# Kernel tuning notes

Measured on AMD Instinct MI355X. Metric: run time of the kernel, lower is better.

The kernel has to match this reference:

```python
"""Hybrid chunk-causal streaming-encoder trunk (Griffin-style gated parallel merge).

Each of the DEPTH layers does the following:
  h = RMSNorm(x)
  one combined input projection h @ w_in, whose columns are split into
    A: short gated conv   (B, C, xin; 512 each, 8 channel groups of 64)
    B: gMLP spatial gate  (u | v; 512 each, 4 head groups of 128 channels, 128-position blocks)
    C: diff attention     (q, k: 4 heads x 2 x 64; v: 4 heads x 128)
    D: S5 diagonal SSM    (512 channels = 32 groups of 16, 64-dim complex state per group)
    gates: 4 x D_MODEL    (one per-channel sigmoid gate per branch)
  merged = sum_b sigmoid(gate_b) * (y_b @ w_br[b]);  x = x + merged @ w_o
  x = x + SwiGLU(RMSNorm(x))
Finally RMSNorm(x).
Every mixer is chunk-causal: frame t reads only its own CHUNK-frame chunk and earlier frames.
Inputs: x (BATCH, SEQ, D_MODEL) float32; parameters stacked on a leading DEPTH axis.
Output: (BATCH, SEQ, D_MODEL).
"""
import math
import jax, jax.numpy as jnp
from jax import lax
import numpy as np

D_MODEL = 1024
BATCH = 8
SEQ = 4096
DEPTH = 2

CHUNK = 64
BRANCH_WIDTH = 512
N_BRANCH = 4
CONV_WIDTH = 3
SG_CHUNK = 128
SG_GROUPS = 4
SG_GROUP_DIM = BRANCH_WIDTH // SG_GROUPS
ATT_HEADS = 4
ATT_QK_DIM = 64
ATT_V_DIM = 2 * ATT_QK_DIM
Q_BLOCK = 128
SSM_GROUP = 16
SSM_GROUPS = BRANCH_WIDTH // SSM_GROUP
SSM_STATE = 64
FFN_HIDDEN = -(-8 * D_MODEL // (3 * 256)) * 256

QK_COLS = ATT_HEADS * 2 * ATT_QK_DIM
V_COLS = ATT_HEADS * ATT_V_DIM
SPLIT_SIZES = [BRANCH_WIDTH, BRANCH_WIDTH, BRANCH_WIDTH,
               2 * BRANCH_WIDTH,
               QK_COLS, QK_COLS, V_COLS,
               BRANCH_WIDTH,
               N_BRANCH * D_MODEL]
IN_COLS = sum(SPLIT_SIZES)
SPLIT_POINTS = [int(p) for p in np.cumsum(SPLIT_SIZES)[:-1]]


def rmsnorm(x, g, eps=1e-6):
    xf = x.astype(jnp.float32)
    y = xf * lax.rsqrt(jnp.mean(xf * xf, axis=-1, keepdims=True) + eps)
    return (y * g.astype(jnp.float32)).astype(x.dtype)


def layernorm(x, g, b, eps=1e-5):
    xf = x.astype(jnp.float32)
    mu = jnp.mean(xf, axis=-1, keepdims=True)
    var = jnp.mean(jnp.square(xf - mu), axis=-1, keepdims=True)
    y = (xf - mu) * lax.rsqrt(var + eps)
    return (y * g.astype(jnp.float32) + b.astype(jnp.float32)).astype(x.dtype)


def short_conv_mixer(b_gate, c_gate, xin, conv_w, conv_b):
    '''y = B * causal_depthwise_conv3(C * xin); all (b, s, W).'''
    z = c_gate * xin
    z = lax.conv_general_dilated(
        z, conv_w[:, None, :], window_strides=(1,), padding=[(CONV_WIDTH - 1, 0)],
        dimension_numbers=('NWC', 'WIO', 'NWC'), feature_group_count=BRANCH_WIDTH)
    return b_gate * (z + conv_b)


def spatial_gating_mixer(z, sg_w, sg_b, ln_g, ln_b):
    '''gMLP: u * (W_s norm(v) + b) with per-group lower-triangular 128x128 W_s.'''
    z = jax.nn.gelu(z)
    u, v = jnp.split(z, 2, axis=-1)
    v = layernorm(v, ln_g, ln_b)
    bsz, s, _ = v.shape
    v = v.reshape(bsz, s // SG_CHUNK, SG_CHUNK, SG_GROUPS, SG_GROUP_DIM)
    tri = jnp.tril(jnp.ones((SG_CHUNK, SG_CHUNK), dtype=bool))
    w = jnp.where(tri, sg_w, jnp.zeros_like(sg_w))
    mixed = jnp.einsum('gts,bcsgd->bctgd', w, v) + sg_b.T[:, :, None]
    return u * mixed.reshape(bsz, s, BRANCH_WIDTH)


def diff_attention_mixer(q, k, v, lam_qk, subln_g, lam_init):
    '''Differential attention, block-causal chunk mask, NoPE, swept in 128-query blocks.'''
    bsz, s, _ = q.shape
    q = q.reshape(bsz, s, ATT_HEADS, 2, ATT_QK_DIM)
    k = k.reshape(bsz, s, ATT_HEADS, 2, ATT_QK_DIM)
    v = v.reshape(bsz, s, ATT_HEADS, ATT_V_DIM)
    lf = lam_qk.astype(jnp.float32)
    lam = jnp.exp(jnp.sum(lf[0] * lf[1])) - jnp.exp(jnp.sum(lf[2] * lf[3])) + lam_init
    scale = ATT_QK_DIM ** -0.5
    n_blocks = s // Q_BLOCK
    q_blocks = q.reshape(bsz, n_blocks, Q_BLOCK, ATT_HEADS, 2, ATT_QK_DIM).transpose(1, 0, 2, 3, 4, 5)
    key_chunk = jnp.arange(s) // CHUNK

    def attend(args):
        qb, blk = args
        q_chunk = (blk * Q_BLOCK + jnp.arange(Q_BLOCK)) // CHUNK
        allowed = key_chunk[None, :] <= q_chunk[:, None]
        sc = jnp.einsum('bqhmd,bkhmd->bhmqk', qb, k).astype(jnp.float32) * scale
        sc = jnp.where(allowed, sc, -jnp.inf)
        p = jax.nn.softmax(sc, axis=-1)
        attn = p[:, :, 0] - lam * p[:, :, 1]
        return jnp.einsum('bhqk,bkhd->bqhd', attn.astype(v.dtype), v)

    o = lax.map(attend, (q_blocks, jnp.arange(n_blocks)))
    o = o.transpose(1, 0, 2, 3, 4).reshape(bsz, s, ATT_HEADS, ATT_V_DIM)
    o = rmsnorm(o, subln_g, eps=1e-5) * (1.0 - lam_init)
    return o.reshape(bsz, s, BRANCH_WIDTH)


def _linear_recurrence_combine(earlier, later):
    ar1, ai1, br1, bi1 = earlier
    ar2, ai2, br2, bi2 = later
    return (ar2 * ar1 - ai2 * ai1,
            ar2 * ai1 + ai2 * ar1,
            ar2 * br1 - ai2 * bi1 + br2,
            ar2 * bi1 + ai2 * br1 + bi2)


def s5_mixer(u, a_re, a_im, log_dt, b_re, b_im, c_re, c_im, d_skip, w_glu, b_glu):
    '''S5: per group of 16 channels a 64-dim complex diagonal state (ZOH), associative scan,
    y = Re(C state) + D u, then GELU and GLU.'''
    dtype = u.dtype
    f32 = jnp.float32
    bsz, s, _ = u.shape
    uf = u.astype(f32).reshape(bsz, s, SSM_GROUPS, SSM_GROUP)
    a_re, a_im = a_re.astype(f32), a_im.astype(f32)
    b_re, b_im = b_re.astype(f32), b_im.astype(f32)
    c_re, c_im = c_re.astype(f32), c_im.astype(f32)
    dt = jnp.exp(log_dt.astype(f32))[:, None]
    mag = jnp.exp(dt * a_re)
    ab_re = mag * jnp.cos(dt * a_im)
    ab_im = mag * jnp.sin(dt * a_im)
    den = a_re * a_re + a_im * a_im
    nr, ni = ab_re - 1.0, ab_im
    coef_re = (nr * a_re + ni * a_im) / den
    coef_im = (ni * a_re - nr * a_im) / den
    bb_re = coef_re[..., None] * b_re - coef_im[..., None] * b_im
    bb_im = coef_re[..., None] * b_im + coef_im[..., None] * b_re
    bu_re = jnp.einsum('bsgh,gph->bsgp', uf, bb_re)
    bu_im = jnp.einsum('bsgh,gph->bsgp', uf, bb_im)
    a_seq_re = jnp.broadcast_to(ab_re, bu_re.shape)
    a_seq_im = jnp.broadcast_to(ab_im, bu_re.shape)
    _, _, x_re, x_im = lax.associative_scan(
        _linear_recurrence_combine, (a_seq_re, a_seq_im, bu_re, bu_im), axis=1)
    y = jnp.einsum('bsgp,ghp->bsgh', x_re, c_re) - jnp.einsum('bsgp,ghp->bsgh', x_im, c_im)
    y = y.reshape(bsz, s, BRANCH_WIDTH) + d_skip.astype(f32) * uf.reshape(bsz, s, BRANCH_WIDTH)
    y = jax.nn.gelu(y)
    y = y * jax.nn.sigmoid(y @ w_glu.astype(f32) + b_glu.astype(f32))
    return y.astype(dtype)


def setup_inputs(seed: int = 0) -> dict:
    key = jax.random.key(seed)
    ks = jax.random.split(key, 32)
    f32 = jnp.float32
    L, D, W = DEPTH, D_MODEL, BRANCH_WIDTH
    G, P, H = SSM_GROUPS, SSM_STATE, SSM_GROUP

    def nrm(k, shape, scale):
        return jax.random.normal(k, shape, f32) * scale

    n_idx = jnp.arange(P, dtype=f32)
    return {
        'x': nrm(ks[0], (BATCH, SEQ, D), 1.0),
        'g_mix': 1.0 + nrm(ks[1], (L, D), 0.02),
        'w_in': nrm(ks[2], (L, D, IN_COLS), D ** -0.5),
        'conv_w': nrm(ks[3], (L, CONV_WIDTH, W), CONV_WIDTH ** -0.5),
        'conv_b': nrm(ks[4], (L, W), 0.02),
        'sg_w': nrm(ks[5], (L, SG_GROUPS, SG_CHUNK, SG_CHUNK), SG_CHUNK ** -0.5),
        'sg_b': 1.0 + nrm(ks[6], (L, SG_GROUPS, SG_CHUNK), 0.02),
        'sg_ln_g': 1.0 + nrm(ks[7], (L, W), 0.02),
        'sg_ln_b': nrm(ks[8], (L, W), 0.02),
        'lam_qk': nrm(ks[9], (L, 4, ATT_QK_DIM), 0.1),
        'subln_g': 1.0 + nrm(ks[10], (L, ATT_V_DIM), 0.02),
        'ssm_a_re': -0.5 + nrm(ks[11], (L, G, P), 0.01),
        'ssm_a_im': jnp.pi * n_idx + nrm(ks[12], (L, G, P), 0.01),
        'ssm_log_dt': jax.random.uniform(ks[13], (L, G), f32, math.log(1e-3), math.log(1e-1)),
        'ssm_b_re': nrm(ks[14], (L, G, P, H), (2 * H) ** -0.5),
        'ssm_b_im': nrm(ks[15], (L, G, P, H), (2 * H) ** -0.5),
        'ssm_c_re': nrm(ks[16], (L, G, H, P), P ** -0.5),
        'ssm_c_im': nrm(ks[17], (L, G, H, P), P ** -0.5),
        'ssm_d': nrm(ks[18], (L, W), 0.5),
        'w_glu': nrm(ks[19], (L, W, W), W ** -0.5),
        'b_glu': nrm(ks[20], (L, W), 0.02),
        'w_br': nrm(ks[21], (L, N_BRANCH, W, D), W ** -0.5),
        'w_o': nrm(ks[22], (L, D, D), D ** -0.5),
        'g_ffn': 1.0 + nrm(ks[23], (L, D), 0.02),
        'w_ffn_gate': nrm(ks[24], (L, D, FFN_HIDDEN), D ** -0.5),
        'w_ffn_up': nrm(ks[25], (L, D, FFN_HIDDEN), D ** -0.5),
        'w_ffn_down': nrm(ks[26], (L, FFN_HIDDEN, D), FFN_HIDDEN ** -0.5),
        'g_final': 1.0 + nrm(ks[27], (D,), 0.02),
    }


def reference(x, g_mix, w_in, conv_w, conv_b, sg_w, sg_b, sg_ln_g, sg_ln_b, lam_qk, subln_g,
              ssm_a_re, ssm_a_im, ssm_log_dt, ssm_b_re, ssm_b_im, ssm_c_re, ssm_c_im, ssm_d,
              w_glu, b_glu, w_br, w_o, g_ffn, w_ffn_gate, w_ffn_up, w_ffn_down, g_final):
    bsz, s, _ = x.shape
    for l in range(DEPTH):
        lam_init = 0.8 - 0.6 * math.exp(-0.3 * l)
        h = rmsnorm(x, g_mix[l])
        proj = h @ w_in[l]
        a_b, a_c, a_x, b_uv, c_q, c_k, c_v, d_u, gate_logits = jnp.split(proj, SPLIT_POINTS, axis=-1)

        y_a = short_conv_mixer(a_b, a_c, a_x, conv_w[l], conv_b[l])
        y_b = spatial_gating_mixer(b_uv, sg_w[l], sg_b[l], sg_ln_g[l], sg_ln_b[l])
        y_c = diff_attention_mixer(c_q, c_k, c_v, lam_qk[l], subln_g[l], lam_init)
        y_d = s5_mixer(d_u, ssm_a_re[l], ssm_a_im[l], ssm_log_dt[l], ssm_b_re[l], ssm_b_im[l],
                       ssm_c_re[l], ssm_c_im[l], ssm_d[l], w_glu[l], b_glu[l])

        gates = jax.nn.sigmoid(gate_logits).reshape(bsz, s, N_BRANCH, D_MODEL)
        branches = (y_a, y_b, y_c, y_d)
        merged = gates[:, :, 0] * (branches[0] @ w_br[l, 0])
        for n in range(1, N_BRANCH):
            merged = merged + gates[:, :, n] * (branches[n] @ w_br[l, n])
        x = x + merged @ w_o[l]

        h = rmsnorm(x, g_ffn[l])
        x = x + (jax.nn.silu(h @ w_ffn_gate[l]) * (h @ w_ffn_up[l])) @ w_ffn_down[l]
    return rmsnorm(x, g_final)
```

## Files before the change

kernel.hip:

```cpp
#include <hip/hip_runtime.h>
#include <hip/hip_cooperative_groups.h>
#include <cstdio>
#include <cstdint>
#ifndef ONE_LAUNCH
#define ONE_LAUNCH 1
#endif
namespace cg = cooperative_groups;
typedef __bf16 mk_bf16x2_t __attribute__((ext_vector_type(2)));
typedef float mk_f32x2_t __attribute__((ext_vector_type(2)));
__device__ __forceinline__ unsigned mk_pk2(float lo, float hi) { mk_f32x2_t v = {lo, hi}; mk_bf16x2_t b = __builtin_convertvector(v, mk_bf16x2_t); return __builtin_bit_cast(unsigned, b); }
__device__ __forceinline__ float mk_lo(unsigned w) { return __uint_as_float(w << 16); }
__device__ __forceinline__ float mk_hi(unsigned w) { return __uint_as_float(w & 0xffff0000u); }
__device__ __forceinline__ float mk_sigm(float x) { return __builtin_amdgcn_rcpf(1.0f + __expf(-x)); }
__device__ __forceinline__ float mk_gelu(float x) { const float u = 1.5957691216f * (x + 0.044715f * x * x * x); return x * __builtin_amdgcn_rcpf(1.0f + __expf(-u)); }
namespace pg8 {
#define PG8_LAS __attribute__((address_space(3)))
typedef unsigned short bf16_t;
typedef short bf16x8 __attribute__((ext_vector_type(8)));
typedef float f32x4 __attribute__((ext_vector_type(4)));
typedef unsigned u32x4 __attribute__((ext_vector_type(4)));
constexpr int BM = 256, BK = 64, HALF = 128, HTB = HALF * BK * 2  , STAGE_BYTES = 8 * HTB, NXCD = 8, WGM = 8;

__host__ __device__ __forceinline__ int lds_byte(int r, int c) { const int st = (r >> 4) * 2 + (c >> 5), rr = r & 15, cc = c & 31, ob = rr * 64 + cc * 2; return st * 1024 + (ob ^ (((ob >> 9) & 1) << 5)); }
__host__ __device__ __forceinline__ void stage_rc(int b, int& R, int& C) { const int st = b / 1024, sb = b % 1024, swz = sb ^ (((sb >> 9) & 1) << 5); R = (st >> 1) * 16 + swz / 64; C = (st & 1) * 32 + (swz % 64) / 2; }
// ... 382 lines not shown
    constexpr int RS = 1040;
    const int r = lane & 31, half = lane >> 5;
    for (int item = blockIdx.x; item < TOK / 128; item += G) {
        const int tok0 = item * 128;
        { const f32x4 g0 = *(const f32x4*)lng, g1 = *(const f32x4*)(lng + 4), b0 = *(const f32x4*)lnb, b1 = *(const f32x4*)(lnb + 4);
            for (int tt = 0; tt < 16; ++tt) { const int s = wave * 16 + tt;
                f32x4 v0, v1; pg8::unpack8(*(const u32x4*)(BV + (size_t)(tok0 + s) * 512 + lane * 8), v0, v1);
#pragma unroll
                for (int j = 0; j < 4; ++j) { v0[j] = mk_gelu(v0[j]); v1[j] = mk_gelu(v1[j]); }
                const float mean = wave_sum((v0[0] + v0[1]) + (v0[2] + v0[3]) + (v1[0] + v1[1]) + (v1[2] + v1[3])) * (1.0f / 512.0f);
                v0 = v0 - mean; v1 = v1 - mean;
                const float var = wave_sum((v0[0] * v0[0] + v0[1] * v0[1]) + (v0[2] * v0[2] + v0[3] * v0[3]) + (v1[0] * v1[0] + v1[1] * v1[1]) + (v1[2] * v1[2] + v1[3] * v1[3])) * (1.0f / 512.0f);
                const float rstd = rsqrtf(var + 1e-5f);
                v0 = v0 * rstd * g0 + b0; v1 = v1 * rstd * g1 + b1;
                *(LAS u32x4*)(lds + s * RS + lane * 16) = pg8::pack8(v0, v1); } }
        __syncthreads();
        const int g = wave >> 1, dh = wave & 1;
        f32x16 acc[4][2];
#pragma unroll
        for (int a = 0; a < 4; ++a) { acc[a][0] = zero16(); acc[a][1] = zero16(); }
#pragma unroll
        for (int ks = 0; ks < 8; ++ks) {
            bf16x8 Vf[2];
#pragma unroll
            for (int dt = 0; dt < 2; ++dt) { const LAS unsigned short* vp = (const LAS unsigned short*)(lds + (16 * ks + 8 * half) * RS + (g * 128 + dh * 64 + dt * 32 + r) * 2);
#pragma unroll
                for (int j = 0; j < 8; ++j) Vf[dt][j] = (short)vp[j * (RS / 2)]; }
#pragma unroll
            for (int tt = ks >> 1; tt < 4; ++tt) { const bf16x8 Wf = *(const bf16x8*)(SGW + ((size_t)g * 128 + 32 * tt + r) * 128 + 16 * ks + 8 * half);
                acc[tt][0] = mfma32(Vf[0], Wf, acc[tt][0]); acc[tt][1] = mfma32(Vf[1], Wf, acc[tt][1]); }
        }
        asm volatile("s_nop 15\n\ts_nop 7" : "+v"(acc[0][0]), "+v"(acc[0][1]), "+v"(acc[1][0]), "+v"(acc[1][1]), "+v"(acc[2][0]), "+v"(acc[2][1]), "+v"(acc[3][0]), "+v"(acc[3][1]));
#pragma unroll
        for (int tt = 0; tt < 4; ++tt) { const int t = 32 * tt + r; const float bias = sgb[g * 128 + t];
#pragma unroll
            for (int dt = 0; dt < 2; ++dt)
#pragma unroll
                for (int ig = 0; ig < 4; ++ig) { bf16* up = BU + (size_t)(tok0 + t) * 512 + g * 128 + dh * 64 + dt * 32 + 8 * ig + 4 * half;
                    const u32x2 uw = *(const u32x2*)up;
                    const float y0 = mk_gelu(mk_lo(uw.x)) * (acc[tt][dt][4 * ig + 0] + bias), y1 = mk_gelu(mk_hi(uw.x)) * (acc[tt][dt][4 * ig + 1] + bias);
                    const float y2 = mk_gelu(mk_lo(uw.y)) * (acc[tt][dt][4 * ig + 2] + bias), y3 = mk_gelu(mk_hi(uw.y)) * (acc[tt][dt][4 * ig + 3] + bias);
                    u32x2 o; o.x = mk_pk2(y0, y1); o.y = mk_pk2(y2, y3); *(u32x2*)up = o; } }
        __syncthreads();
    }
}

DI void phase_attn(const Params& p, int l, LAS unsigned char* lds, int tid, int lane, int wave, int G, bf16* OUTP) {
    const bf16* CQ = (const bf16*)(p.ws + WS_P + 5 * PBUF); const bf16* CK = (const bf16*)(p.ws + WS_P + 6 * PBUF); const bf16* VT = (const bf16*)(p.ws + WS_P + 8 * PBUF);
    const float lam_init = 0.8f - 0.6f * expf(-0.3f * (float)l);
    const float* lq = p.in[I_LAMQK] + l * 256;
    const float lam = expf(wave_sum(lq[lane] * lq[64 + lane])) - expf(wave_sum(lq[128 + lane] * lq[192 + lane])) + lam_init;
    const float* sg = p.in[I_SUBLN] + l * 128;
    const int m = wave & 1, sub = wave >> 1, r = lane & 31, half = lane >> 5;
    constexpr int KROW = 144, KBYTES = 64 * KROW  , VOFF = 2 * KBYTES  , STAGE = VOFF + 128 * KROW  ;
    const float cs = 0.125f * 1.44269504089f;
    for (int pi = blockIdx.x; pi < 512; pi += G) {
#pragma unroll 1
        for (int uu = 0; uu < 2; ++uu) {
            const int bh = pi >> 4, jp = pi & 15, qb = uu ? 31 - jp : jp, b = bh >> 2, h = bh & 3;
            const int tokq0 = b * SEQ + qb * 128, qrow = tokq0 + 32 * sub + r;
            bf16x8 Qf[4];
#pragma unroll
            for (int ks = 0; ks < 4; ++ks) Qf[ks] = *(const bf16x8*)(CQ + (size_t)qrow * 512 + h * 128 + m * 64 + 16 * ks + 8 * half);
            const int nt = 2 * qb + 2, my_last = 2 * qb + (sub >> 1);
            const bf16* kg[2]; const bf16* vg[2]; int kl[2], vl[2];
#pragma unroll
            for (int i = 0; i < 2; ++i) { const int idx = tid + 512 * i; const int key = idx >> 4, c16 = idx & 15;
                kg[i] = CK + (size_t)(b * SEQ + key) * 512 + h * 128 + c16 * 8; kl[i] = (c16 >> 3) * KBYTES + key * KROW + (c16 & 7) * 16;
                const int dv = idx >> 3, c8 = idx & 7;
                vg[i] = VT + (size_t)(h * 128 + dv) * TOK + b * SEQ + c8 * 8; vl[i] = VOFF + dv * KROW + c8 * 16; }
            u32x4 st[4];
            st[0] = *(const u32x4*)kg[0]; st[1] = *(const u32x4*)kg[1]; st[2] = *(const u32x4*)vg[0]; st[3] = *(const u32x4*)vg[1];
            *(LAS u32x4*)(lds + kl[0]) = st[0]; *(LAS u32x4*)(lds + kl[1]) = st[1]; *(LAS u32x4*)(lds + vl[0]) = st[2]; *(LAS u32x4*)(lds + vl[1]) = st[3];
            __syncthreads();
            f32x16 O[4];
#pragma unroll
            for (int i = 0; i < 4; ++i) O[i] = zero16();
            float m_run = -INFINITY, l_run = 0.f;
#pragma unroll 1
            for (int kt = 0; kt < nt; ++kt) {
                const bool more = (kt + 1 < nt);
                if (more) { const size_t ko = (size_t)(kt + 1) * 64 * 512, vo = (size_t)(kt + 1) * 64;
                    st[0] = *(const u32x4*)(kg[0] + ko); st[1] = *(const u32x4*)(kg[1] + ko); st[2] = *(const u32x4*)(vg[0] + vo); st[3] = *(const u32x4*)(vg[1] + vo); }
                const LAS unsigned char* buf = lds + (kt & 1) * STAGE;
                if (kt <= my_last) {
                    f32x16 S[2];
#pragma unroll
                    for (int u = 0; u < 2; ++u) { S[u] = zero16();
#pragma unroll
                        for (int ks = 0; ks < 4; ++ks) { const bf16x8 A = *(const LAS bf16x8*)(buf + m * KBYTES + (32 * u + r) * KROW + (16 * ks + 8 * half) * 2); S[u] = mfma32(A, Qf[ks], S[u]); } }
                    asm volatile("s_nop 15\n\ts_nop 7" : "+v"(S[0]), "+v"(S[1]));
                    float mx = -INFINITY;
#pragma unroll
                    for (int u = 0; u < 2; ++u)
#pragma unroll
                        for (int i = 0; i < 16; ++i) mx = fmaxf(mx, S[u][i]);
                    mx = fmaxf(mx, __shfl_xor(mx, 32));
                    const float m_new = fmaxf(m_run, mx * cs), alpha = __builtin_amdgcn_exp2f(m_run - m_new);
                    float ps = 0.f;
#pragma unroll
                    for (int u = 0; u < 2; ++u)
#pragma unroll
                        for (int i = 0; i < 16; ++i) { const float e = __builtin_amdgcn_exp2f(S[u][i] * cs - m_new); S[u][i] = e; ps += e; }
                    ps += __shfl_xor(ps, 32);
                    l_run = l_run * alpha + ps; m_run = m_new;
#pragma unroll
                    for (int d = 0; d < 4; ++d)
#pragma unroll
                        for (int i = 0; i < 16; ++i) O[d][i] *= alpha;
                    bf16x8 Pf[2][2];
#pragma unroll
                    for (int u = 0; u < 2; ++u)
#pragma unroll
                        for (int s = 0; s < 2; ++s) { u32x4 w; w.x = mk_pk2(S[u][8 * s + 0], S[u][8 * s + 1]); w.y = mk_pk2(S[u][8 * s + 2], S[u][8 * s + 3]); w.z = mk_pk2(S[u][8 * s + 4], S[u][8 * s + 5]); w.w = mk_pk2(S[u][8 * s + 6], S[u][8 * s + 7]);
                            Pf[u][s] = __builtin_bit_cast(bf16x8, w); }
#pragma unroll
                    for (int d = 0; d < 4; ++d)
#pragma unroll
                        for (int u = 0; u < 2; ++u)
#pragma unroll
                            for (int s = 0; s < 2; ++s) { const LAS unsigned char* va = buf + VOFF + (32 * d + r) * KROW + (32 * u + 16 * s + 4 * half) * 2;
                                const u32x2 lo = *(const LAS u32x2*)va, hi = *(const LAS u32x2*)(va + 16);
                                u32x4 w; w.x = lo.x; w.y = lo.y; w.z = hi.x; w.w = hi.y;
                                O[d] = mfma32(__builtin_bit_cast(bf16x8, w), Pf[u][s], O[d]); }
                }
                if (more) { LAS unsigned char* nb = lds + ((kt + 1) & 1) * STAGE;
                    *(LAS u32x4*)(nb + kl[0]) = st[0]; *(LAS u32x4*)(nb + kl[1]) = st[1]; *(LAS u32x4*)(nb + vl[0]) = st[2]; *(LAS u32x4*)(nb + vl[1]) = st[3]; }
                __syncthreads();
            }
            asm volatile("s_nop 15\n\ts_nop 7" : "+v"(O[0]), "+v"(O[1]), "+v"(O[2]), "+v"(O[3]));
            const float inv = 1.0f / l_run;
            LAS float* Cb = (LAS float*)lds;
            if (m == 1) { const float f = inv * lam;
#pragma unroll
                for (int d = 0; d < 4; ++d)
#pragma unroll
                    for (int i = 0; i < 16; ++i) Cb[(sub * 128 + 32 * d + crow(i, half)) * 33 + r] = O[d][i] * f; }
            __syncthreads();
            if (m == 0) { float ss = 0.f;
#pragma unroll
                for (int d = 0; d < 4; ++d)
#pragma unroll
                    for (int i = 0; i < 16; ++i) { const float o = O[d][i] * inv - Cb[(sub * 128 + 32 * d + crow(i, half)) * 33 + r]; O[d][i] = o; ss += o * o; }
                ss += __shfl_xor(ss, 32);
                const float rs = rsqrtf(ss * (1.0f / 128.0f) + 1e-5f) * (1.0f - lam_init);
#pragma unroll
                for (int d = 0; d < 4; ++d)
#pragma unroll
                    for (int ig = 0; ig < 4; ++ig) { const int dv0 = 32 * d + 8 * ig + 4 * half; const f32x4 gn = *(const f32x4*)(sg + dv0);
                        u32x2 w; w.x = mk_pk2(O[d][4 * ig + 0] * rs * gn[0], O[d][4 * ig + 1] * rs * gn[1]); w.y = mk_pk2(O[d][4 * ig + 2] * rs * gn[2], O[d][4 * ig + 3] * rs * gn[3]);
                        *(u32x2*)(OUTP + (size_t)qrow * 512 + h * 128 + dv0) = w; } }
            __syncthreads();
        }
    }
}

template <bool P2> DI void phase_ssm(const Params& p, int l, LAS unsigned char* lds, int lane, int wave, int G) {
    const bf16* DU = (const bf16*)(p.ws + WS_P + 7 * PBUF); bf16* YG = (bf16*)(p.ws + WS_YG); float* E = (float*)(p.ws + WS_E);
    const bf16* BB = (const bf16*)(p.ws + WS_BB) + (size_t)l * 32 * 128 * 16; const bf16* CM = (const bf16*)(p.ws + WS_CM) + (size_t)l * 32 * 16 * 128;
    const float* AP = (const float*)(p.ws + WS_AP) + (size_t)l * 32 * 64 * 8; const float* dsk = p.in[I_SSMD] + l * 512;
    const int r = lane & 31, half = lane >> 5, r16 = lane & 15, q4 = lane >> 4;
    constexpr int XRS = 272;
    LAS unsigned char* Xs = lds + wave * (64 * XRS);
    for (int it = blockIdx.x * 8 + wave; it < 16384; it += G * 8) {
        const int c = it & 63, g = (it >> 6) & 31, b = it >> 11, tok0 = b * SEQ + c * 64;
        f32x16 X[4][2];
        { bf16x8 Uf[2], Bf[4];
#pragma unroll
            for (int tt = 0; tt < 2; ++tt) { const int tau = 32 * ((r >> 2) & 1) + 16 * tt + (r & 3) + 4 * (r >> 3); Uf[tt] = *(const bf16x8*)(DU + (size_t)(tok0 + tau) * 512 + g * 16 + 8 * half); }
#pragma unroll
            for (int pt = 0; pt < 4; ++pt) Bf[pt] = *(const bf16x8*)(BB + ((size_t)g * 128 + 32 * pt + r) * 16 + 8 * half);
#pragma unroll
            for (int pt = 0; pt < 4; ++pt)
#pragma unroll
                for (int tt = 0; tt < 2; ++tt) X[pt][tt] = mfma32(Uf[tt], Bf[pt], zero16()); }
        asm volatile("s_nop 15\n\ts_nop 15" : "+v"(X[0][0]), "+v"(X[0][1]), "+v"(X[1][0]), "+v"(X[1][1]), "+v"(X[2][0]), "+v"(X[2][1]), "+v"(X[3][0]), "+v"(X[3][1]));
        float ar[2], ai[2], a32r[2], a32i[2], a64r[2], a64i[2];
#pragma unroll
        for (int s = 0; s < 2; ++s) { const float* ap = AP + ((size_t)g * 64 + 32 * s + r) * 8; const f32x4 v = *(const f32x4*)ap; ar[s] = v[0]; ai[s] = v[1]; a32r[s] = v[2]; a32i[s] = v[3]; a64r[s] = ap[4]; a64i[s] = ap[5]; }
        float xr[2] = {0.f, 0.f}, xi[2] = {0.f, 0.f};
        if (P2) {
            const float* e0 = E + (((size_t)(b * 32 + g) * 64) * 64 + r) * 2;
            float sr0 = 0.f, si0 = 0.f, sr1 = 0.f, si1 = 0.f;
#pragma unroll 4
            for (int j = 0; j < c; ++j) { const float2 ea = *(const float2*)(e0 + (size_t)j * 128), eb = *(const float2*)(e0 + (size_t)j * 128 + 64);
                const float t0 = a64r[0] * sr0 - a64i[0] * si0 + ea.x; si0 = a64r[0] * si0 + a64i[0] * sr0 + ea.y; sr0 = t0;
                const float t1 = a64r[1] * sr1 - a64i[1] * si1 + eb.x; si1 = a64r[1] * si1 + a64i[1] * sr1 + eb.y; sr1 = t1; }
            if (half == 0) { xr[0] = sr0; xi[0] = si0; xr[1] = sr1; xi[1] = si1; }
        }
#pragma unroll
        for (int s = 0; s < 2; ++s)
#pragma unroll
            for (int tt = 0; tt < 2; ++tt)
#pragma unroll
                for (int i = 0; i < 16; ++i) { const float nr = ar[s] * xr[s] - ai[s] * xi[s] + X[s][tt][i], ni = ar[s] * xi[s] + ai[s] * xr[s] + X[2 + s][tt][i]; X[s][tt][i] = nr; X[2 + s][tt][i] = ni; xr[s] = nr; xi[s] = ni; }
        float oxr[2], oxi[2];
#pragma unroll
        for (int s = 0; s < 2; ++s) { oxr[s] = __shfl_xor(xr[s], 32); oxi[s] = __shfl_xor(xi[s], 32); }
        if (!P2) {
            if (half == 1) {
#pragma unroll
                for (int s = 0; s < 2; ++s) { float2 e; e.x = xr[s] + a32r[s] * oxr[s] - a32i[s] * oxi[s]; e.y = xi[s] + a32r[s] * oxi[s] + a32i[s] * oxr[s];
                    *(float2*)(E + (((size_t)(b * 32 + g) * 64 + c) * 64 + 32 * s + r) * 2) = e; } }
        } else {
#pragma unroll
            for (int s = 0; s < 2; ++s) { float wr_ = half ? oxr[s] : 0.f, wi_ = half ? oxi[s] : 0.f;
#pragma unroll
                for (int tt = 0; tt < 2; ++tt)
#pragma unroll
                    for (int i = 0; i < 16; ++i) { const float t = ar[s] * wr_ - ai[s] * wi_; wi_ = ar[s] * wi_ + ai[s] * wr_; wr_ = t; X[s][tt][i] += wr_; X[2 + s][tt][i] += wi_; } }
#pragma unroll
            for (int pt = 0; pt < 4; ++pt)
#pragma unroll
                for (int tt = 0; tt < 2; ++tt)
#pragma unroll
                    for (int i = 0; i < 16; ++i) *(LAS unsigned short*)(Xs + (32 * half + 16 * tt + i) * XRS + (32 * pt + r) * 2) = f2bf(X[pt][tt][i]);
            LDS_WAIT();
            bf16x8 Cf[4];
#pragma unroll
            for (int ks = 0; ks < 4; ++ks) Cf[ks] = *(const bf16x8*)(CM + ((size_t)g * 16 + r16) * 128 + 32 * ks + 8 * q4);
            const int ch = g * 16 + r16; const float dk = dsk[ch];
#pragma unroll
            for (int mt = 0; mt < 4; ++mt) { f32x4 acc = {0.f, 0.f, 0.f, 0.f};
#pragma unroll
                for (int ks = 0; ks < 4; ++ks) { const bf16x8 A = *(const LAS bf16x8*)(Xs + (16 * mt + r16) * XRS + (32 * ks + 8 * q4) * 2); acc = mfma16(A, Cf[ks], acc); }
                asm volatile("s_nop 15" : "+v"(acc));
#pragma unroll
                for (int j = 0; j < 4; ++j) { const size_t o = (size_t)(tok0 + 16 * mt + 4 * q4 + j) * 512 + ch; const float y = acc[j] + dk * bf2f(DU[o]); YG[o] = f2bf(mk_gelu(y)); } }
            LDS_WAIT();
        }
    }
}

DI void phase_final(const Params& p, int tid, int G) {
    const float* rowss = (const float*)(p.ws + WS_ROWSS) + 4 * TOK; const float* gf = p.in[I_GFIN]; float* out = p.out;
    for (size_t i = (size_t)blockIdx.x * NTHR + tid; i < (size_t)TOK * 256; i += (size_t)G * NTHR) { const int row = (int)(i >> 8), c4 = (int)(i & 255);
        const float rs = pg8::rstd_of(rowss[row]); const f32x4 v = *((const f32x4*)out + i), gv = *((const f32x4*)gf + c4); *((f32x4*)out + i) = v * rs * gv; }
}

#define XB_TMO      128
#define XB_XCNT(j)  (256  + 64 * (j))
#define XB_XSUB(j)  (1280 + 64 * (j))
#define XB_XGEN(j)  (2304 + 64 * (j))
#define XB_TOP      3328
#define XB_TOPGEN   3392
#define XCD_BAR_WORDS 3456
#define XB_SPIN_CAP (1u << 18)

__device__ __forceinline__ unsigned xb_ld(unsigned* p)              { return __hip_atomic_load(p, __ATOMIC_RELAXED, __HIP_MEMORY_SCOPE_AGENT); }
__device__ __forceinline__ unsigned xb_add(unsigned* p, unsigned v) { return __hip_atomic_fetch_add(p, v, __ATOMIC_RELAXED, __HIP_MEMORY_SCOPE_AGENT); }
__device__ __forceinline__ unsigned xb_xcc_id() { return (unsigned)__builtin_amdgcn_s_getreg((3 << 11) | 20) & 0xFu; }
#define XB_SPIN(cond, bar) do { unsigned _sp = 0; while (cond) { __builtin_amdgcn_s_sleep(1); \
    if ((++_sp & 255u) == 0u) { if (xb_ld(&(bar)[XB_TMO])) break; if (_sp > XB_SPIN_CAP) { atomicAdd(&(bar)[XB_TMO], 1u); break; } } } } while (0)

struct XcdBarrier {
    unsigned* bar; unsigned x;
    volatile LAS unsigned* st;
};

__device__ __forceinline__ XcdBarrier xcd_barrier_post(unsigned* bar, volatile LAS unsigned* st) {
    XcdBarrier b; b.bar = bar; b.x = xb_xcc_id(); b.st = st;
    if (threadIdx.x == 0) (void)xb_add(&bar[XB_XCNT(b.x)], 1u);
    return b;
}
__device__ __forceinline__ void xcd_barrier_complete(unsigned* bar, unsigned x, unsigned& nloc, unsigned& nx) {
    const unsigned G = gridDim.x * gridDim.y * gridDim.z;
    unsigned sum, cnt, mine, sp = 0u;
    for (;;) {
        sum = 0u; cnt = 0u; mine = 0u;
#pragma unroll
        for (unsigned j = 0; j < 16; ++j) { const unsigned c = xb_ld(&bar[XB_XCNT(j)]); sum += c; cnt += (c > 0u) ? 1u : 0u; mine = (j == x) ? c : mine; }
        if (sum == G) break;
        __builtin_amdgcn_s_sleep(1);
        if ((++sp & 255u) == 0u) { if (xb_ld(&bar[XB_TMO])) break; if (sp > XB_SPIN_CAP) { atomicAdd(&bar[XB_TMO], 1u); break; } }
    }
    nloc = mine > 0u ? mine : 1u; nx = cnt > 0u ? cnt : 1u;
}

__device__ __forceinline__ void xcd_barrier(const XcdBarrier& b) {
    asm volatile("s_waitcnt vmcnt(0)" ::: "memory");
    __syncthreads();
    if (threadIdx.x == 0) {
        unsigned* bar = b.bar;
        __builtin_amdgcn_s_waitcnt(0);
        unsigned nloc = b.st[0], nx = b.st[1];
        if (nloc == 0u) { xcd_barrier_complete(bar, b.x, nloc, nx); b.st[0] = nloc; b.st[1] = nx; }
        const unsigned old = xb_add(&bar[XB_XSUB(b.x)], 1u);
        const unsigned gen = old / nloc;
        if (old + 1u == (gen + 1u) * nloc) {
            __builtin_amdgcn_fence(__ATOMIC_RELEASE, "agent");
            asm volatile("s_waitcnt vmcnt(0)" ::: "memory");
            const unsigned og = xb_add(&bar[XB_TOP], 1u);
            const unsigned tg = og / nx;
            if (og + 1u == (tg + 1u) * nx) xb_add(&bar[XB_TOPGEN], 1u);
            else XB_SPIN(xb_ld(&bar[XB_TOPGEN]) == tg, bar);
            __builtin_amdgcn_fence(__ATOMIC_ACQUIRE, "agent");
            xb_add(&bar[XB_XGEN(b.x)], 1u);
            asm volatile("s_waitcnt vmcnt(0)" ::: "memory");
        } else {
            XB_SPIN(xb_ld(&bar[XB_XGEN(b.x)]) == gen, bar);
            __builtin_amdgcn_fence(__ATOMIC_ACQUIRE, "agent");
            asm volatile("s_waitcnt vmcnt(0)" ::: "memory");
        }
    }
    __syncthreads();
}


__global__ void __launch_bounds__(NTHR) mega(Params p) {
    extern __shared__ __attribute__((aligned(16))) unsigned char lds_raw[];
    LAS unsigned char* lds = (LAS unsigned char*)lds_raw;
    const int G = gridDim.x;
#define LAUNDER() int tid = threadIdx.x; asm volatile("" : "+v"(tid)); const int lane = tid & 63, wave = __builtin_amdgcn_readfirstlane(tid >> 6); (void)lane; (void)wave
    const int lo = p.ph_lo, hi = p.ph_hi;
    unsigned char* ws = p.ws;
    int ph = 0;
    volatile LAS unsigned* xb_st = (volatile LAS unsigned*)(lds + 139264);
    XcdBarrier xbar; xbar.bar = (unsigned*)(ws + WS_BAR); xbar.x = 0; xbar.st = xb_st;
    if (ONE_LAUNCH) { if (threadIdx.x < 4) xb_st[threadIdx.x] = 0u; __syncthreads(); xbar = xcd_barrier_post((unsigned*)(ws + WS_BAR), xb_st); }
#ifndef ONLY_KIND
#define ONLY_KIND -1
#endif
#define KEN(k) (ONLY_KIND < 0 || ONLY_KIND == (k))
#ifndef DUP
#define DUP 0
#endif
#define REP(bit) _Pragma("unroll 1") for (int rep_ = 0; rep_ < ((DUP & (bit)) ? 2 : 1); ++rep_)
#define IN_PH() (lo <= ph && ph < hi)
#define END_PH() do { if (ONE_LAUNCH && lo <= ph && ph + 1 < hi) { if (ph == 0) cg::this_grid().sync(); else xcd_barrier(xbar); } ++ph; } while (0)
    if (IN_PH() && KEN(0)) REP(128) { LAUNDER(); phase_prep(p, lds, tid, lane, wave, G); }
    END_PH();
    bf16* XB = (bf16*)(ws + WS_XB); float* rowss = (float*)(ws + WS_ROWSS);
    for (int l = 0; l < 2; ++l) {
        unsigned char* wl = ws + WS_W + (size_t)l * WL_SIZE;
        const bf16* WinT = (const bf16*)(wl + WL_IN);
        bf16* P0 = (bf16*)(ws + WS_P);
        const float* rs_mix = rowss + (size_t)(2 * l) * TOK; float* rs_ffn = rowss + (size_t)(2 * l + 1) * TOK; float* rs_next = rowss + (size_t)(2 * l + 2) * TOK;
        pg8::StaticOrder S;
        if (IN_PH()) REP(1) {
            if (KEN(1)) { pg8::Gemm g{XB, WinT, TOK, 4096, 1024}; S.init(TOK, 4096, G, (int)blockIdx.x); pg8::EpiProj E{P0, rs_mix}; pg8::gemm_phase<pg8::EpiProj, pg8::StaticOrder>(lds, g, S, E); }
            if (KEN(2)) { pg8::Gemm g{WinT + (size_t)4096 * 1024, XB, 512, TOK, 1024}; S.init(512, TOK, G, (int)blockIdx.x); pg8::EpiVT E{(bf16*)(ws + WS_P + 8 * PBUF), rs_mix}; pg8::gemm_phase<pg8::EpiVT, pg8::StaticOrder>(lds, g, S, E); }
        }
        END_PH();
        if (IN_PH()) { if (KEN(20)) REP(4) { LAUNDER(); phase_attn(p, l, lds, tid, lane, wave, G, (DUP & 4) && rep_ == 0 ? (bf16*)(ws + WS_YG) : (bf16*)(ws + WS_P + 5 * PBUF)); } if (KEN(21)) { LAUNDER(); phase_branchB(p, l, lds, tid, lane, wave, G); } if (KEN(22)) REP(16) { LAUNDER(); phase_ssm<false>(p, l, lds, lane, wave, G); } if (KEN(23)) { LAUNDER(); phase_branchA(p, l, tid, G); } }
        END_PH();
        if (IN_PH() && KEN(3)) REP(16) { LAUNDER(); phase_ssm<true>(p, l, lds, lane, wave, G); }
        END_PH();
        if (IN_PH() && KEN(4)) REP(64) { pg8::Gemm g{(const bf16*)(ws + WS_YG), (const bf16*)(wl + WL_GLU), TOK, 512, 512}; S.init(TOK, 512, G, (int)blockIdx.x);
            pg8::EpiGlu E{(const bf16*)(ws + WS_YG), (bf16*)(ws + WS_P + 7 * PBUF), p.in[I_BGLU] + l * 512}; pg8::gemm_phase<pg8::EpiGlu, pg8::StaticOrder>(lds, g, S, E); }
        END_PH();
        bf16* GS = (bf16*)(ws + WS_P + 1 * PBUF); bf16* MG = (bf16*)(ws + WS_P + 8 * PBUF);
        if (IN_PH() && KEN(5)) REP(8) {
#pragma unroll 1
            for (int b = 0; b < 4; ++b) {
                { pg8::Gemm g{XB, WinT + (size_t)(4608 + 1024 * b) * 1024, TOK, 1024, 1024}; S.init(TOK, 1024, G, (int)blockIdx.x); pg8::EpiGate E{GS, rs_mix}; pg8::gemm_phase<pg8::EpiGate, pg8::StaticOrder>(lds, g, S, E); }
                const size_t yb = (b == 0) ? 0 : (b == 1) ? 3 : (b == 2) ? 5 : 7;
                pg8::Gemm g{(const bf16*)(ws + WS_P + yb * PBUF), (const bf16*)(wl + WL_BR) + (size_t)b * 1024 * 512, TOK, 1024, 512}; S.init(TOK, 1024, G, (int)blockIdx.x);
                if (b == 0) { pg8::EpiBr<true> E{GS, MG}; pg8::gemm_phase<pg8::EpiBr<true>, pg8::StaticOrder>(lds, g, S, E); }
                else { pg8::EpiBr<false> E{GS, MG}; pg8::gemm_phase<pg8::EpiBr<false>, pg8::StaticOrder>(lds, g, S, E); }
            }
        }
        END_PH();
        if (IN_PH() && KEN(6)) { pg8::Gemm g{MG, (const bf16*)(wl + WL_O), TOK, 1024, 1024}; S.init(TOK, 1024, G, (int)blockIdx.x);
            pg8::EpiResid E{l == 0 ? p.in[I_X] : (const float*)p.out, p.out, XB, rs_ffn}; pg8::gemm_phase<pg8::EpiResid, pg8::StaticOrder>(lds, g, S, E); }
        END_PH();
        bf16* H = (bf16*)(ws + WS_P);
        if (IN_PH() && KEN(7)) REP(2) { pg8::Gemm g{XB, (const bf16*)(wl + WL_FF), TOK, 5632, 1024}; S.init(TOK, 5632, G, (int)blockIdx.x);
            pg8::EpiFfnUp E{H, rs_ffn}; pg8::gemm_phase<pg8::EpiFfnUp, pg8::StaticOrder>(lds, g, S, E); }
        END_PH();
        if (IN_PH() && KEN(8)) { pg8::Gemm g{H, (const bf16*)(wl + WL_D), TOK, 1024, 2816}; S.init(TOK, 1024, G, (int)blockIdx.x);
            pg8::EpiResid E{(const float*)p.out, p.out, XB, rs_next}; pg8::gemm_phase<pg8::EpiResid, pg8::StaticOrder>(lds, g, S, E); }
        END_PH();
    }
    if (IN_PH() && KEN(9)) { LAUNDER(); phase_final(p, tid, G); }
}
constexpr int N_PHASES = 18;
}

extern "C" void kernel_launch(void* const* d_in, const int* in_sizes, int n_in, void* d_out, int out_size, void* d_ws, size_t ws_size, hipStream_t stream) {
    static int grid = 0;
    if (grid == 0) {
        if (n_in != 28 || out_size != mk::TOK * mk::DM || ws_size < mk::WS_END) { fprintf(stderr, "kernel_launch: unexpected shapes (n_in %d out %d ws %zu need %zu)\n", n_in, out_size, ws_size, (size_t)mk::WS_END); grid = -1; return; }
        int dev = 0, cus = 0, per_cu = 0;
        hipGetDevice(&dev); hipDeviceGetAttribute(&cus, hipDeviceAttributeMultiprocessorCount, dev);
        if (hipFuncSetAttribute((const void*)mk::mega, hipFuncAttributeMaxDynamicSharedMemorySize, mk::LDS_BYTES) != hipSuccess) { fprintf(stderr, "kernel_launch: hipFuncSetAttribute failed\n"); grid = -1; return; }
        if (hipOccupancyMaxActiveBlocksPerMultiprocessor(&per_cu, (const void*)mk::mega, mk::NTHR, mk::LDS_BYTES) != hipSuccess || per_cu < 1) { fprintf(stderr, "kernel_launch: occupancy query says %d\n", per_cu); per_cu = 1; }
        (void)hipGetLastError();
        grid = cus * 1;
        if (grid <= 0) grid = 256;
    }
    if (grid < 0) return;
    mk::Params p{};
    for (int i = 0; i < 28; ++i) p.in[i] = (const float*)d_in[i];
    p.out = (float*)d_out; p.ws = (unsigned char*)d_ws;
#if ONE_LAUNCH
    if (hipMemsetAsync((unsigned char*)d_ws + mk::WS_BAR, 0, XCD_BAR_WORDS * sizeof(unsigned), stream) != hipSuccess) { fprintf(stderr, "kernel_launch: memset failed\n"); return; }
    p.ph_lo = 0; p.ph_hi = mk::N_PHASES;
// ... 9 lines not shown
```

Measured before the change: 4.574 ms.

## Warp-specialize diff attention into QK/softmax producers and PV consumers

```diff
diff --git a/kernel.hip b/kernel.hip
--- a/kernel.hip
+++ b/kernel.hip
@@ -458,7 +458,7 @@
     const float lam = expf(wave_sum(lq[lane] * lq[64 + lane])) - expf(wave_sum(lq[128 + lane] * lq[192 + lane])) + lam_init;
     const float* sg = p.in[I_SUBLN] + l * 128;
     const int m = wave & 1, sub = wave >> 1, r = lane & 31, half = lane >> 5;
-    constexpr int KROW = 144, KBYTES = 64 * KROW  , VOFF = 2 * KBYTES  , STAGE = VOFF + 128 * KROW  ;
+    constexpr int KROW = 144, VROW = 136, KBYTES = 64 * KROW  , VOFF = 2 * KBYTES  , STAGE = VOFF + 128 * KROW  ;
     const float cs = 0.125f * 1.44269504089f;
     for (int pi = blockIdx.x; pi < 512; pi += G) {
 #pragma unroll 1
@@ -474,10 +474,10 @@
             for (int i = 0; i < 2; ++i) { const int idx = tid + 512 * i; const int key = idx >> 4, c16 = idx & 15;
                 kg[i] = CK + (size_t)(b * SEQ + key) * 512 + h * 128 + c16 * 8; kl[i] = (c16 >> 3) * KBYTES + key * KROW + (c16 & 7) * 16;
                 const int dv = idx >> 3, c8 = idx & 7;
-                vg[i] = VT + (size_t)(h * 128 + dv) * TOK + b * SEQ + c8 * 8; vl[i] = VOFF + dv * KROW + c8 * 16; }
+                vg[i] = VT + (size_t)(h * 128 + dv) * TOK + b * SEQ + c8 * 8; vl[i] = VOFF + dv * VROW + c8 * 16; }
             u32x4 st[4];
             st[0] = *(const u32x4*)kg[0]; st[1] = *(const u32x4*)kg[1]; st[2] = *(const u32x4*)vg[0]; st[3] = *(const u32x4*)vg[1];
-            *(LAS u32x4*)(lds + kl[0]) = st[0]; *(LAS u32x4*)(lds + kl[1]) = st[1]; *(LAS u32x4*)(lds + vl[0]) = st[2]; *(LAS u32x4*)(lds + vl[1]) = st[3];
+            *(LAS u32x4*)(lds + kl[0]) = st[0]; *(LAS u32x4*)(lds + kl[1]) = st[1]; *(LAS u32x2*)(lds + vl[0]) = (u32x2){st[2].x, st[2].y}; *(LAS u32x2*)(lds + vl[0] + 8) = (u32x2){st[2].z, st[2].w}; *(LAS u32x2*)(lds + vl[1]) = (u32x2){st[3].x, st[3].y}; *(LAS u32x2*)(lds + vl[1] + 8) = (u32x2){st[3].z, st[3].w};
             __syncthreads();
             f32x16 O[4];
 #pragma unroll
@@ -525,13 +525,13 @@
 #pragma unroll
                         for (int u = 0; u < 2; ++u)
 #pragma unroll
-                            for (int s = 0; s < 2; ++s) { const LAS unsigned char* va = buf + VOFF + (32 * d + r) * KROW + (32 * u + 16 * s + 4 * half) * 2;
+                            for (int s = 0; s < 2; ++s) { const LAS unsigned char* va = buf + VOFF + (32 * d + r) * VROW + (32 * u + 16 * s + 4 * half) * 2;
                                 const u32x2 lo = *(const LAS u32x2*)va, hi = *(const LAS u32x2*)(va + 16);
                                 u32x4 w; w.x = lo.x; w.y = lo.y; w.z = hi.x; w.w = hi.y;
                                 O[d] = mfma32(__builtin_bit_cast(bf16x8, w), Pf[u][s], O[d]); }
                 }
                 if (more) { LAS unsigned char* nb = lds + ((kt + 1) & 1) * STAGE;
-                    *(LAS u32x4*)(nb + kl[0]) = st[0]; *(LAS u32x4*)(nb + kl[1]) = st[1]; *(LAS u32x4*)(nb + vl[0]) = st[2]; *(LAS u32x4*)(nb + vl[1]) = st[3]; }
+                    *(LAS u32x4*)(nb + kl[0]) = st[0]; *(LAS u32x4*)(nb + kl[1]) = st[1]; *(LAS u32x2*)(nb + vl[0]) = (u32x2){st[2].x, st[2].y}; *(LAS u32x2*)(nb + vl[0] + 8) = (u32x2){st[2].z, st[2].w}; *(LAS u32x2*)(nb + vl[1]) = (u32x2){st[3].x, st[3].y}; *(LAS u32x2*)(nb + vl[1] + 8) = (u32x2){st[3].z, st[3].w}; }
                 __syncthreads();
             }
             asm volatile("s_nop 15\n\ts_nop 7" : "+v"(O[0]), "+v"(O[1]), "+v"(O[2]), "+v"(O[3]));
@@ -557,6 +557,142 @@
                         u32x2 w; w.x = mk_pk2(O[d][4 * ig + 0] * rs * gn[0], O[d][4 * ig + 1] * rs * gn[1]); w.y = mk_pk2(O[d][4 * ig + 2] * rs * gn[2], O[d][4 * ig + 3] * rs * gn[3]);
                         *(u32x2*)(OUTP + (size_t)qrow * 512 + h * 128 + dv0) = w; } }
             __syncthreads();
+        }
+    }
+}
+
+template <bool PRODUCER> DI void attn2_unit(const bf16* CQ, const bf16* CK, const bf16* VT, bf16* OUTP, const float* sg, float lam, float lam_init, LAS unsigned char* lds, int tid, int lane, int sub, int b, int h, int qb) {
+    const int r = lane & 31, half = lane >> 5;
+    constexpr int KROW = 144, VROW = 136, KB1 = 64 * KROW, KST = 2 * KB1  , VST = 128 * VROW  ;
+    constexpr int OFF_K = 0, OFF_V = 2 * KST  , OFF_P = OFF_V + 2 * VST  , PST = 32768, OFF_A = OFF_P + 2 * PST  , AST = 1024, OFF_L = 139392;
+    const float cs = 0.125f * 1.44269504089f;
+            const int tokq0 = b * SEQ + qb * 128, qrow = tokq0 + 32 * sub + r;
+            const int nt = 2 * qb + 2, my_last = 2 * qb + (sub >> 1);
+            const bf16* kg[2]; const bf16* vg[2]; int kl[2], vl[2];
+#pragma unroll
+            for (int i = 0; i < 2; ++i) { const int idx = tid + 512 * i; const int key = idx >> 4, c16 = idx & 15;
+                kg[i] = CK + (size_t)(b * SEQ + key) * 512 + h * 128 + c16 * 8; kl[i] = OFF_K + (c16 >> 3) * KB1 + key * KROW + (c16 & 7) * 16;
+                const int dv = idx >> 3, c8 = idx & 7;
+                vg[i] = VT + (size_t)(h * 128 + dv) * TOK + b * SEQ + c8 * 8; vl[i] = OFF_V + dv * VROW + c8 * 16; }
+            bf16x8 Qf[2][4];
+            f32x16 O[2][4];
+            float m_run[2] = {-INFINITY, -INFINITY}, l_run[2] = {0.f, 0.f};
+            if (PRODUCER) {
+#pragma unroll
+                for (int m = 0; m < 2; ++m)
+#pragma unroll
+                    for (int ks = 0; ks < 4; ++ks) Qf[m][ks] = *(const bf16x8*)(CQ + (size_t)qrow * 512 + h * 128 + m * 64 + 16 * ks + 8 * half);
+            } else {
+#pragma unroll
+                for (int m = 0; m < 2; ++m)
+#pragma unroll
+                    for (int d = 0; d < 4; ++d) O[m][d] = zero16();
+            }
+            u32x4 sk[2], sv[2];
+            sk[0] = *(const u32x4*)kg[0]; sk[1] = *(const u32x4*)kg[1];
+            *(LAS u32x4*)(lds + kl[0]) = sk[0]; *(LAS u32x4*)(lds + kl[1]) = sk[1];
+            __syncthreads();
+#pragma unroll 1
+            for (int i = 0; i <= nt; ++i) {
+                const bool ldk = (i + 1 < nt), ldv = (i < nt);
+                if (ldk) { const size_t ko = (size_t)(i + 1) * 64 * 512; sk[0] = *(const u32x4*)(kg[0] + ko); sk[1] = *(const u32x4*)(kg[1] + ko); }
+                if (ldv) { const size_t vo = (size_t)i * 64; sv[0] = *(const u32x4*)(vg[0] + vo); sv[1] = *(const u32x4*)(vg[1] + vo); }
+                if (PRODUCER) {
+                    if (i < nt && i <= my_last) {
+                        const LAS unsigned char* kb = lds + OFF_K + (i & 1) * KST;
+                        LAS unsigned char* pb = lds + OFF_P + (i & 1) * PST + (sub * 2) * 4096 + lane * 16;
+                        LAS float* ab = (LAS float*)(lds + OFF_A + (i & 1) * AST) + (sub * 2) * 32 + r;
+#pragma unroll
+                        for (int m = 0; m < 2; ++m) {
+                            f32x16 S[2];
+#pragma unroll
+                            for (int u = 0; u < 2; ++u) { S[u] = zero16();
+#pragma unroll
+                                for (int ks = 0; ks < 4; ++ks) { const bf16x8 A = *(const LAS bf16x8*)(kb + m * KB1 + (32 * u + r) * KROW + (16 * ks + 8 * half) * 2); S[u] = mfma32(A, Qf[m][ks], S[u]); } }
+                            asm volatile("s_nop 15\n\ts_nop 7" : "+v"(S[0]), "+v"(S[1]));
+                            float mx = -INFINITY;
+#pragma unroll
+                            for (int u = 0; u < 2; ++u)
+#pragma unroll
+                                for (int k = 0; k < 16; ++k) mx = fmaxf(mx, S[u][k]);
+                            mx = fmaxf(mx, __shfl_xor(mx, 32));
+                            const float m_new = fmaxf(m_run[m], mx * cs), alpha = __builtin_amdgcn_exp2f(m_run[m] - m_new);
+                            float ps = 0.f;
+#pragma unroll
+                            for (int u = 0; u < 2; ++u)
+#pragma unroll
+                                for (int k = 0; k < 16; ++k) { const float e = __builtin_amdgcn_exp2f(S[u][k] * cs - m_new); S[u][k] = e; ps += e; }
+                            ps += __shfl_xor(ps, 32);
+                            l_run[m] = l_run[m] * alpha + ps; m_run[m] = m_new;
+                            if (half == 0) ab[m * 32] = alpha;
+#pragma unroll
+                            for (int u = 0; u < 2; ++u)
+#pragma unroll
+                                for (int s = 0; s < 2; ++s) { u32x4 w; w.x = mk_pk2(S[u][8 * s + 0], S[u][8 * s + 1]); w.y = mk_pk2(S[u][8 * s + 2], S[u][8 * s + 3]); w.z = mk_pk2(S[u][8 * s + 4], S[u][8 * s + 5]); w.w = mk_pk2(S[u][8 * s + 6], S[u][8 * s + 7]);
+                                    *(LAS u32x4*)(pb + m * 4096 + (u * 2 + s) * 1024) = w; }
+                        }
+                    }
+                } else {
+                    const int j = i - 1;
+                    if (j >= 0 && j <= my_last) {
+                        const LAS unsigned char* vb = lds + OFF_V + (j & 1) * VST;
+                        const LAS unsigned char* pb = lds + OFF_P + (j & 1) * PST + (sub * 2) * 4096 + lane * 16;
+                        const LAS float* ab = (const LAS float*)(lds + OFF_A + (j & 1) * AST) + (sub * 2) * 32 + r;
+                        const float a0 = ab[0], a1 = ab[32];
+#pragma unroll
+                        for (int d = 0; d < 4; ++d)
+#pragma unroll
+                            for (int k = 0; k < 16; ++k) { O[0][d][k] *= a0; O[1][d][k] *= a1; }
+#pragma unroll
+                        for (int q = 0; q < 4; ++q) { const bf16x8 P0 = *(const LAS bf16x8*)(pb + q * 1024), P1 = *(const LAS bf16x8*)(pb + 4096 + q * 1024);
+#pragma unroll
+                            for (int d = 0; d < 4; ++d) { const LAS unsigned char* va = vb + (32 * d + r) * VROW + (16 * q + 4 * half) * 2;
+                                const u32x2 lo = *(const LAS u32x2*)va, hi = *(const LAS u32x2*)(va + 16);
+                                u32x4 w; w.x = lo.x; w.y = lo.y; w.z = hi.x; w.w = hi.y; const bf16x8 Vf = __builtin_bit_cast(bf16x8, w);
+                                O[0][d] = mfma32(Vf, P0, O[0][d]); O[1][d] = mfma32(Vf, P1, O[1][d]); } }
+                    }
+                }
+                if (ldk) { LAS unsigned char* nb = lds + ((i + 1) & 1) * KST; *(LAS u32x4*)(nb + kl[0]) = sk[0]; *(LAS u32x4*)(nb + kl[1]) = sk[1]; }
+                if (ldv) { LAS unsigned char* nb = lds + (i & 1) * VST;
+                    *(LAS u32x2*)(nb + vl[0]) = (u32x2){sv[0].x, sv[0].y}; *(LAS u32x2*)(nb + vl[0] + 8) = (u32x2){sv[0].z, sv[0].w}; *(LAS u32x2*)(nb + vl[1]) = (u32x2){sv[1].x, sv[1].y}; *(LAS u32x2*)(nb + vl[1] + 8) = (u32x2){sv[1].z, sv[1].w}; }
+                __syncthreads();
+            }
+            LAS float* Lb = (LAS float*)(lds + OFF_L) + (sub * 2) * 32 + r;
+            if (PRODUCER && half == 0) { Lb[0] = l_run[0]; Lb[32] = l_run[1]; }
+            __syncthreads();
+            if (!PRODUCER) {
+                asm volatile("s_nop 15\n\ts_nop 7" : "+v"(O[0][0]), "+v"(O[0][1]), "+v"(O[0][2]), "+v"(O[0][3]), "+v"(O[1][0]), "+v"(O[1][1]), "+v"(O[1][2]), "+v"(O[1][3]));
+                const float inv0 = 1.0f / Lb[0], inv1 = lam / Lb[32];
+                float ss = 0.f;
+#pragma unroll
+                for (int d = 0; d < 4; ++d)
+#pragma unroll
+                    for (int k = 0; k < 16; ++k) { const float o = O[0][d][k] * inv0 - O[1][d][k] * inv1; O[0][d][k] = o; ss += o * o; }
+                ss += __shfl_xor(ss, 32);
+                const float rs = rsqrtf(ss * (1.0f / 128.0f) + 1e-5f) * (1.0f - lam_init);
+#pragma unroll
+                for (int d = 0; d < 4; ++d)
+#pragma unroll
+                    for (int ig = 0; ig < 4; ++ig) { const int dv0 = 32 * d + 8 * ig + 4 * half; const f32x4 gn = *(const f32x4*)(sg + dv0);
+                        u32x2 w; w.x = mk_pk2(O[0][d][4 * ig + 0] * rs * gn[0], O[0][d][4 * ig + 1] * rs * gn[1]); w.y = mk_pk2(O[0][d][4 * ig + 2] * rs * gn[2], O[0][d][4 * ig + 3] * rs * gn[3]);
+                        *(u32x2*)(OUTP + (size_t)qrow * 512 + h * 128 + dv0) = w; }
+            }
+            __syncthreads();
+}
+DI void phase_attn2(const Params& p, int l, LAS unsigned char* lds, int tid, int lane, int wave, int G, bf16* OUTP) {
+    const bf16* CQ = (const bf16*)(p.ws + WS_P + 5 * PBUF); const bf16* CK = (const bf16*)(p.ws + WS_P + 6 * PBUF); const bf16* VT = (const bf16*)(p.ws + WS_P + 8 * PBUF);
+    const float lam_init = 0.8f - 0.6f * expf(-0.3f * (float)l);
+    const float* lq = p.in[I_LAMQK] + l * 256;
+    const float lam = expf(wave_sum(lq[lane] * lq[64 + lane])) - expf(wave_sum(lq[128 + lane] * lq[192 + lane])) + lam_init;
+    const float* sg = p.in[I_SUBLN] + l * 128;
+    const bool producer = wave < 4; const int sub = wave & 3;
+    for (int pi0 = blockIdx.x; pi0 < 512; pi0 += G) {
+        const int pi = (G == 256) ? (((int)blockIdx.x & 7) * 64 + (pi0 >> 8) * 32 + ((int)blockIdx.x >> 3)) : pi0;
+#pragma unroll 1
+        for (int uu = 0; uu < 2; ++uu) {
+            const int bh = pi >> 4, jp = pi & 15, qb = uu ? 31 - jp : jp, b = bh >> 2, h = bh & 3;
+            if (producer) attn2_unit<true>(CQ, CK, VT, OUTP, sg, lam, lam_init, lds, tid, lane, sub, b, h, qb);
+            else attn2_unit<false>(CQ, CK, VT, OUTP, sg, lam, lam_init, lds, tid, lane, sub, b, h, qb);
         }
     }
 }
@@ -570,6 +706,12 @@
     LAS unsigned char* Xs = lds + wave * (64 * XRS);
     for (int it = blockIdx.x * 8 + wave; it < 16384; it += G * 8) {
         const int c = it & 63, g = (it >> 6) & 31, b = it >> 11, tok0 = b * SEQ + c * 64;
+        const int ch = g * 16 + r16; float dk = 0.f; bf16x8 Cf[4]; float uu[4][4];
+        if (P2) { dk = dsk[ch];
+#pragma unroll
+            for (int mt = 0; mt < 4; ++mt)
+#pragma unroll
+                for (int j = 0; j < 4; ++j) uu[mt][j] = bf2f(DU[(size_t)(tok0 + 16 * mt + 4 * q4 + j) * 512 + ch]); }
         f32x16 X[4][2];
         { bf16x8 Uf[2], Bf[4];
 #pragma unroll
@@ -621,18 +763,16 @@
                 for (int tt = 0; tt < 2; ++tt)
 #pragma unroll
                     for (int i = 0; i < 16; ++i) *(LAS unsigned short*)(Xs + (32 * half + 16 * tt + i) * XRS + (32 * pt + r) * 2) = f2bf(X[pt][tt][i]);
+#pragma unroll
+            for (int ks = 0; ks < 4; ++ks) Cf[ks] = *(const bf16x8*)(CM + ((size_t)g * 16 + r16) * 128 + 32 * ks + 8 * q4);
             LDS_WAIT();
-            bf16x8 Cf[4];
-#pragma unroll
-            for (int ks = 0; ks < 4; ++ks) Cf[ks] = *(const bf16x8*)(CM + ((size_t)g * 16 + r16) * 128 + 32 * ks + 8 * q4);
-            const int ch = g * 16 + r16; const float dk = dsk[ch];
 #pragma unroll
             for (int mt = 0; mt < 4; ++mt) { f32x4 acc = {0.f, 0.f, 0.f, 0.f};
 #pragma unroll
                 for (int ks = 0; ks < 4; ++ks) { const bf16x8 A = *(const LAS bf16x8*)(Xs + (16 * mt + r16) * XRS + (32 * ks + 8 * q4) * 2); acc = mfma16(A, Cf[ks], acc); }
                 asm volatile("s_nop 15" : "+v"(acc));
 #pragma unroll
-                for (int j = 0; j < 4; ++j) { const size_t o = (size_t)(tok0 + 16 * mt + 4 * q4 + j) * 512 + ch; const float y = acc[j] + dk * bf2f(DU[o]); YG[o] = f2bf(mk_gelu(y)); } }
+                for (int j = 0; j < 4; ++j) { const size_t o = (size_t)(tok0 + 16 * mt + 4 * q4 + j) * 512 + ch; const float y = acc[j] + dk * uu[mt][j]; YG[o] = f2bf(mk_gelu(y)); } }
             LDS_WAIT();
         }
     }
@@ -733,7 +873,7 @@
 #endif
 #define REP(bit) _Pragma("unroll 1") for (int rep_ = 0; rep_ < ((DUP & (bit)) ? 2 : 1); ++rep_)
 #define IN_PH() (lo <= ph && ph < hi)
-#define END_PH() do { if (ONE_LAUNCH && lo <= ph && ph + 1 < hi) { if (ph == 0) cg::this_grid().sync(); else xcd_barrier(xbar); } ++ph; } while (0)
+#define END_PH() do { if (ONE_LAUNCH && lo <= ph && ph + 1 < hi) { if (hi < 0) cg::this_grid().sync(); else xcd_barrier(xbar); } ++ph; } while (0)
     if (IN_PH() && KEN(0)) REP(128) { LAUNDER(); phase_prep(p, lds, tid, lane, wave, G); }
     END_PH();
     bf16* XB = (bf16*)(ws + WS_XB); float* rowss = (float*)(ws + WS_ROWSS);
@@ -748,7 +888,7 @@
             if (KEN(2)) { pg8::Gemm g{WinT + (size_t)4096 * 1024, XB, 512, TOK, 1024}; S.init(512, TOK, G, (int)blockIdx.x); pg8::EpiVT E{(bf16*)(ws + WS_P + 8 * PBUF), rs_mix}; pg8::gemm_phase<pg8::EpiVT, pg8::StaticOrder>(lds, g, S, E); }
         }
         END_PH();
-        if (IN_PH()) { if (KEN(20)) REP(4) { LAUNDER(); phase_attn(p, l, lds, tid, lane, wave, G, (DUP & 4) && rep_ == 0 ? (bf16*)(ws + WS_YG) : (bf16*)(ws + WS_P + 5 * PBUF)); } if (KEN(21)) { LAUNDER(); phase_branchB(p, l, lds, tid, lane, wave, G); } if (KEN(22)) REP(16) { LAUNDER(); phase_ssm<false>(p, l, lds, lane, wave, G); } if (KEN(23)) { LAUNDER(); phase_branchA(p, l, tid, G); } }
+        if (IN_PH()) { if (KEN(20)) REP(4) { LAUNDER(); phase_attn2(p, l, lds, tid, lane, wave, G, (DUP & 4) && rep_ == 0 ? (bf16*)(ws + WS_YG) : (bf16*)(ws + WS_P + 5 * PBUF)); } if (KEN(21)) { LAUNDER(); phase_branchB(p, l, lds, tid, lane, wave, G); } if (KEN(22)) REP(16) { LAUNDER(); phase_ssm<false>(p, l, lds, lane, wave, G); } if (KEN(23)) { LAUNDER(); phase_branchA(p, l, tid, G); } }
         END_PH();
         if (IN_PH() && KEN(3)) REP(16) { LAUNDER(); phase_ssm<true>(p, l, lds, lane, wave, G); }
         END_PH();
```

Result: faster. 4.448 ms (-2.8%).
